# Performance work log

Hardware: AMD Instinct MI355X
Metric: run time of the kernel (lower is better)

The kernel has to match this reference:

```python
import math
import jax, jax.numpy as jnp
from jax import lax

D_MODEL = 1024
BATCH = 4
SEQ = 4096
DEPTH = 4

HEAD_DIM = 64
A_HEADS = 4
A_VDIM = 2 * HEAD_DIM
B_HEADS = 8
B_KV_HEADS = 2
B_WINDOW = 128
C_HEADS = 8
C_KV_HEADS = 2
CMP_BLOCK = 32
CMP_STRIDE = 16
CMP_HIDDEN = 256
SEL_BLOCK = 64
N_SELECT = 16
C_WINDOW = 512
MIX_WIDTH = B_HEADS * HEAD_DIM
N_BRANCH = 3
D_FF = 4 * D_MODEL
NUM_BUCKETS = 32
MAX_DISTANCE = 128
TOTAL_HEADS = A_HEADS + B_HEADS + C_HEADS
Q_BLOCK = 128
SEL_Q_BLOCK = 64
NEG_INF = -1e30
FORCE_BONUS = 1e4
EPS = 1e-6

SPLIT_SIZES = (
    A_HEADS * 2 * HEAD_DIM,
    A_HEADS * 2 * HEAD_DIM,
    A_HEADS * A_VDIM,
    B_HEADS * HEAD_DIM,
    B_KV_HEADS * HEAD_DIM,
    B_KV_HEADS * HEAD_DIM,
    C_HEADS * HEAD_DIM,
    6 * C_KV_HEADS * HEAD_DIM,
    C_HEADS * 3,
    N_BRANCH * D_MODEL,
)
IN_COLS = sum(SPLIT_SIZES)


def rms_norm(x, g):
    xf = x.astype(jnp.float32)
    y = xf * lax.rsqrt(jnp.mean(xf * xf, axis=-1, keepdims=True) + EPS)
    return (y * g.astype(jnp.float32)).astype(x.dtype)


def rel_bucket(dist):
    n = jnp.maximum(dist, 0)
    max_exact = NUM_BUCKETS // 2
    nf = jnp.maximum(n, 1).astype(jnp.float32)
    large = max_exact + (jnp.log(nf / max_exact) / math.log(MAX_DISTANCE / max_exact)
                         * (NUM_BUCKETS - max_exact)).astype(jnp.int32)
    large = jnp.minimum(large, NUM_BUCKETS - 1)
    return jnp.where(n < max_exact, n, large)


def diff_attention(q, k, v, lam, bias_tab):
    B, S, H, _, D = q.shape
    nb = S // Q_BLOCK
    scale = D ** -0.5
    k_pos = jnp.arange(S)
    qb = q.reshape(B, nb, Q_BLOCK, H, 2, D).transpose(1, 0, 2, 3, 4, 5)

    def block(args):
        i, qi = args
        q_pos = i * Q_BLOCK + jnp.arange(Q_BLOCK)
        dist = q_pos[:, None] - k_pos[None, :]
        mask = dist >= 0
        bias = bias_tab[rel_bucket(dist)].transpose(2, 0, 1).astype(jnp.float32)
        s = jnp.einsum('bqhcd,bkhcd->cbhqk', qi, k).astype(jnp.float32) * scale + bias
        p = jax.nn.softmax(jnp.where(mask, s, NEG_INF), axis=-1)
        w = p[0] - lam * p[1]
        return jnp.einsum('bhqk,bkhe->bqhe', w.astype(v.dtype), v)

    out = lax.map(block, (jnp.arange(nb), qb))
    return out.transpose(1, 0, 2, 3, 4).reshape(B, S, H, v.shape[-1])


def banded_attention(q, k, v, bias_tab, window, sink=None):
    B, S, H, D = q.shape
    G = k.shape[2]
    R = H // G
    nb = S // Q_BLOCK
    n_prev = -(-window // Q_BLOCK)
    kw = (n_prev + 1) * Q_BLOCK

    def band(t):
        tb = t.reshape(B, nb, Q_BLOCK, G, D)
        tb = jnp.pad(tb, ((0, 0), (n_prev, 0), (0, 0), (0, 0), (0, 0)))
        return jnp.concatenate([tb[:, j:j + nb] for j in range(n_prev + 1)], axis=2)

    kb, vb = band(k), band(v)
    qb = q.reshape(B, nb, Q_BLOCK, G, R, D)
    r = jnp.arange(Q_BLOCK)
    c = jnp.arange(kw)
    dist = n_prev * Q_BLOCK + r[:, None] - c[None, :]
    k_pos = (jnp.arange(nb)[:, None] - n_prev) * Q_BLOCK + c[None, :]
    mask = ((dist >= 0) & (dist < window))[None] & (k_pos >= 0)[:, None, :]
    bias = bias_tab[rel_bucket(dist)].reshape(Q_BLOCK, kw, G, R).transpose(2, 3, 0, 1).astype(jnp.float32)
    s = jnp.einsum('bnqgrd,bnkgd->bngrqk', qb, kb).astype(jnp.float32) * D ** -0.5 + bias
    s = jnp.where(mask[:, None, None], s, NEG_INF)
    if sink is None:
        p = jax.nn.softmax(s, axis=-1)
    else:
        sk = sink.astype(jnp.float32).reshape(G, R, 1, 1)
        m = jnp.maximum(jnp.max(s, axis=-1, keepdims=True), sk)
        e = jnp.exp(s - m)
        p = e / (jnp.sum(e, axis=-1, keepdims=True) + jnp.exp(sk - m))
    o = jnp.einsum('bngrqk,bnkgd->bnqgrd', p.astype(v.dtype), vb)
    return o.reshape(B, S, H, D)


def compress_blocks(t, pos, w1, w2):
    B, S, G, D = t.shape
    nc = (S - CMP_BLOCK) // CMP_STRIDE + 1
    idx = jnp.arange(nc)[:, None] * CMP_STRIDE + jnp.arange(CMP_BLOCK)[None, :]
    blocks = t[:, idx] + pos[None, None, :, None, :]
    flat = blocks.transpose(0, 1, 3, 2, 4).reshape(B, nc, G, CMP_BLOCK * D)
    return jax.nn.gelu(flat @ w1) @ w2


def nsa_attention(q, kc, vc, ks, vs, kw, vw, gates, bias_tab):
    B, S, H, D = q.shape
    G = ks.shape[2]
    R = H // G
    nc = kc.shape[1]
    scale = D ** -0.5
    qg = q.reshape(B, S, G, R, D)
    t_pos = jnp.arange(S)

    c_start = jnp.arange(nc) * CMP_STRIDE
    cmask = (c_start + CMP_BLOCK - 1)[None, :] <= t_pos[:, None]
    s = jnp.einsum('bsgrd,bcgd->bgrsc', qg, kc).astype(jnp.float32) * scale
    p_cmp = jnp.where(cmask, jax.nn.softmax(jnp.where(cmask, s, NEG_INF), axis=-1), 0.0)
    o_cmp = jnp.einsum('bgrsc,bcgd->bsgrd', p_cmp.astype(vc.dtype), vc).reshape(B, S, H, D)

    n_blk = S // SEL_BLOCK
    j_start = jnp.arange(n_blk) * SEL_BLOCK
    overlap = ((c_start[:, None] < j_start[None, :] + SEL_BLOCK)
               & (c_start[:, None] + CMP_BLOCK > j_start[None, :])).astype(jnp.float32)
    imp = jnp.einsum('bgrsc,cj->bgsj', p_cmp, overlap)
    cur = t_pos // SEL_BLOCK
    jj = jnp.arange(n_blk)
    valid = j_start[None, :] <= t_pos[:, None]
    forced = (jj[None, :] == 0) | (jj[None, :] == cur[:, None]) | (jj[None, :] == cur[:, None] - 1)
    score = jnp.where(valid, imp + jnp.where(forced, FORCE_BONUS, 0.0), NEG_INF)
    n_sel = min(N_SELECT, n_blk)
    _, sel_idx = lax.top_k(score, n_sel)

    kbk = ks.reshape(B, n_blk, SEL_BLOCK, G, D).transpose(0, 3, 1, 2, 4)
    vbk = vs.reshape(B, n_blk, SEL_BLOCK, G, D).transpose(0, 3, 1, 2, 4)
    nqb = S // SEL_Q_BLOCK
    qs = qg.reshape(B, nqb, SEL_Q_BLOCK, G, R, D).transpose(1, 0, 2, 3, 4, 5)
    idx_b = sel_idx.reshape(B, G, nqb, SEL_Q_BLOCK, n_sel).transpose(2, 0, 1, 3, 4)
    bi = jnp.arange(B)[:, None, None, None]
    gi = jnp.arange(G)[None, :, None, None]
    bias_g = bias_tab.reshape(NUM_BUCKETS, G, R).transpose(1, 0, 2)

    def sel_block(args):
        i, qi, ii = args
        kg = kbk[bi, gi, ii]
        vg = vbk[bi, gi, ii].reshape(B, G, SEL_Q_BLOCK, n_sel * SEL_BLOCK, D)
        q_pos = i * SEL_Q_BLOCK + jnp.arange(SEL_Q_BLOCK)
        k_pos = (ii[..., None] * SEL_BLOCK + jnp.arange(SEL_BLOCK)).reshape(B, G, SEL_Q_BLOCK, n_sel * SEL_BLOCK)
        dist = q_pos[None, None, :, None] - k_pos
        mask = dist >= 0
        bias = bias_g[gi, rel_bucket(dist)].transpose(0, 1, 4, 2, 3).astype(jnp.float32)
        s = jnp.einsum('bqgrd,bgqnkd->bgrqnk', qi, kg).reshape(B, G, R, SEL_Q_BLOCK, n_sel * SEL_BLOCK)
        s = s.astype(jnp.float32) * scale + bias
        p = jax.nn.softmax(jnp.where(mask[:, :, None], s, NEG_INF), axis=-1)
        return jnp.einsum('bgrqk,bgqkd->bqgrd', p.astype(vg.dtype), vg)

    o_sel = lax.map(sel_block, (jnp.arange(nqb), qs, idx_b))
    o_sel = o_sel.transpose(1, 0, 2, 3, 4, 5).reshape(B, S, H, D)

    o_win = banded_attention(q, kw, vw, bias_tab, C_WINDOW)

    g = jax.nn.sigmoid(gates.astype(jnp.float32)).astype(q.dtype)
    out = g[..., 0:1] * o_cmp + g[..., 1:2] * o_sel + g[..., 2:3] * o_win
    return out.reshape(B, S, H * D)


def setup_inputs(seed: int = 0) -> dict:
    key = jax.random.key(seed)
    ks = jax.random.split(key, 17)

    def nrm(k, shape, scale):
        return jax.random.normal(k, shape, jnp.float32) * scale

    return {
        'x': nrm(ks[0], (BATCH, SEQ, D_MODEL), 1.0),
        'w_in': nrm(ks[1], (DEPTH, D_MODEL, IN_COLS), D_MODEL ** -0.5),
        'qk_gain': 1.0 + nrm(ks[2], (DEPTH, 8, HEAD_DIM), 0.1),
        'diff_lambda': nrm(ks[3], (DEPTH, 4, HEAD_DIM), 0.1),
        'diff_subln': 1.0 + nrm(ks[4], (DEPTH, A_VDIM), 0.1),
        'sinks': nrm(ks[5], (DEPTH, B_HEADS), 0.5),
        'cmp_pos': nrm(ks[6], (DEPTH, 2, CMP_BLOCK, HEAD_DIM), 0.5),
        'cmp_w1': nrm(ks[7], (DEPTH, 2, CMP_BLOCK * HEAD_DIM, CMP_HIDDEN), (CMP_BLOCK * HEAD_DIM) ** -0.5),
        'cmp_w2': nrm(ks[8], (DEPTH, 2, CMP_HIDDEN, HEAD_DIM), CMP_HIDDEN ** -0.5),
        'w_branch': nrm(ks[9], (DEPTH, N_BRANCH, MIX_WIDTH, D_MODEL), MIX_WIDTH ** -0.5),
        'w_out': nrm(ks[10], (DEPTH, D_MODEL, D_MODEL), D_MODEL ** -0.5),
        'norm_mix': 1.0 + nrm(ks[11], (DEPTH, D_MODEL), 0.1),
        'norm_mlp': 1.0 + nrm(ks[12], (DEPTH, D_MODEL), 0.1),
        'w_up': nrm(ks[13], (DEPTH, D_MODEL, D_FF), D_MODEL ** -0.5),
        'w_down': nrm(ks[14], (DEPTH, D_FF, D_MODEL), D_FF ** -0.5),
        'rel_bias': nrm(ks[15], (NUM_BUCKETS, TOTAL_HEADS), 0.5),
    }


def reference(x, w_in, qk_gain, diff_lambda, diff_subln, sinks, cmp_pos, cmp_w1, cmp_w2,
              w_branch, w_out, norm_mix, norm_mlp, w_up, w_down, rel_bias):
    B, S, _ = x.shape
    points = []
    acc = 0
    for size in SPLIT_SIZES[:-1]:
        acc += size
        points.append(acc)
    bias_a = rel_bias[:, :A_HEADS]
    bias_b = rel_bias[:, A_HEADS:A_HEADS + B_HEADS]
    bias_c = rel_bias[:, A_HEADS + B_HEADS:]

    for layer in range(DEPTH):
        h = rms_norm(x, norm_mix[layer])
        proj = h @ w_in[layer]
        aq, ak, av, bq, bk, bv, cq, ckv, cg, mg = jnp.split(proj, points, axis=-1)
        gains = qk_gain[layer]

        aq = rms_norm(aq.reshape(B, S, A_HEADS, 2, HEAD_DIM), gains[0])
        ak = rms_norm(ak.reshape(B, S, A_HEADS, 2, HEAD_DIM), gains[1])
        av = av.reshape(B, S, A_HEADS, A_VDIM)
        lmb = diff_lambda[layer].astype(jnp.float32)
        lam_init = 0.8 - 0.6 * math.exp(-0.3 * layer)
        lam = jnp.exp(jnp.sum(lmb[0] * lmb[1])) - jnp.exp(jnp.sum(lmb[2] * lmb[3])) + lam_init
        oa = diff_attention(aq, ak, av, lam, bias_a)
        oa = (rms_norm(oa, diff_subln[layer]) * (1.0 - lam_init)).reshape(B, S, MIX_WIDTH)

        bq = rms_norm(bq.reshape(B, S, B_HEADS, HEAD_DIM), gains[2])
        bk = rms_norm(bk.reshape(B, S, B_KV_HEADS, HEAD_DIM), gains[3])
        bv = bv.reshape(B, S, B_KV_HEADS, HEAD_DIM)
        ob = banded_attention(bq, bk, bv, bias_b, B_WINDOW, sinks[layer]).reshape(B, S, MIX_WIDTH)

        cq = rms_norm(cq.reshape(B, S, C_HEADS, HEAD_DIM), gains[4])
        ckv = ckv.reshape(B, S, 6, C_KV_HEADS, HEAD_DIM)
        kc = rms_norm(compress_blocks(ckv[:, :, 0], cmp_pos[layer, 0], cmp_w1[layer, 0], cmp_w2[layer, 0]), gains[5])
        vc = compress_blocks(ckv[:, :, 1], cmp_pos[layer, 1], cmp_w1[layer, 1], cmp_w2[layer, 1])
        ksel = rms_norm(ckv[:, :, 2], gains[6])
        kwin = rms_norm(ckv[:, :, 4], gains[7])
        oc = nsa_attention(cq, kc, vc, ksel, ckv[:, :, 3], kwin, ckv[:, :, 5],
                           cg.reshape(B, S, C_HEADS, 3), bias_c)

        branches = jnp.stack([oa, ob, oc], axis=0)
# ... rest of the reference not shown
```

## Files before the change

### kernel.hip

```cpp
#include <hip/hip_runtime.h>
#include <hip/hip_cooperative_groups.h>
#include <cstdio>
namespace cg = cooperative_groups;

typedef unsigned short bf16_t;
using bf16x8 = __attribute__((ext_vector_type(8))) short;
using f32x16 = __attribute__((ext_vector_type(16))) float;
using u32x4 = __attribute__((ext_vector_type(4))) unsigned;
#define DI __device__ __forceinline__
#define MFMA32(a, b, c) __builtin_amdgcn_mfma_f32_32x32x16_bf16((a), (b), (c), 0, 0, 0)

constexpr int S_ = 4096, T_ = 16384, NL = 4;
constexpr int NIN = 6680, NINP = 6912;
constexpr int LDS_BYTES = 147456;
constexpr int NTHR = 512;
constexpr int LDT = 72;
constexpr int LDK1 = 1088, LDK4 = 4160;
constexpr int WT_E = 256 * LDT;

constexpr size_t SZ_WIN = (size_t)NINP * LDK1 * 2;
constexpr size_t SZ_WBR = (size_t)3 * 1024 * 512 * 2;
constexpr size_t SZ_WO = (size_t)1024 * LDK1 * 2;
constexpr size_t SZ_WUP = (size_t)4096 * LDK1 * 2;
constexpr size_t SZ_WDN = (size_t)1024 * LDK4 * 2;
// ... 805 lines not shown
      for (int i = 0; i < 16; ++i) {
        const int d = dt * 32 + 8 * (i >> 2) + 4 * lh + (i & 3);
        const float o = O[dt][i] * inv - lam * xbuf[(qs * 128 + d) * 32 + lr];
        O[dt][i] = o;
        ss += o * o;
      }
    ss += xor32(ss);
    const float r = rsqrtf(ss * (1.f / 128.f) + 1e-6f) * (1.f - li);
    const float* sub = p.diff_subln + layer * 128;
    bf16_t* dst = (dm ? (bf16_t*)(p.ws + WS_END) : aq) + (size_t)(b * S_ + qp) * 512 + h * 128;
#pragma unroll
    for (int dt = 0; dt < 4; ++dt)
#pragma unroll
      for (int qd = 0; qd < 4; ++qd) {
        const int d = dt * 32 + 8 * qd + 4 * lh;
        const float4 g4 = *(const float4*)(sub + d);
        *(uint2*)(dst + d) = make_uint2(pack2(O[dt][4 * qd] * r * g4.x, O[dt][4 * qd + 1] * r * g4.y),
                                        pack2(O[dt][4 * qd + 2] * r * g4.z, O[dt][4 * qd + 3] * r * g4.w));
      }
  }
}

struct KVRegs { u32x4 k0, v0; };
DI void kv_gload(KVRegs& r, const bf16_t* kg, size_t kld, const bf16_t* vg, size_t vld, int key0) {
  const int c0 = tidx();
  r.k0 = *(const u32x4*)(kg + (size_t)(key0 + (c0 >> 3)) * kld + (c0 & 7) * 8);
  r.v0 = *(const u32x4*)(vg + (size_t)(c0 >> 3) * vld + key0 + (c0 & 7) * 8);
}
DI void kv_lstore(const KVRegs& r, bf16_t* Kl, bf16_t* Vl) {
  const int c0 = tidx();
  *(u32x4*)(Kl + (c0 >> 3) * 72 + (c0 & 7) * 8) = r.k0;
  *(u32x4*)(Vl + (c0 >> 3) * 72 + (c0 & 7) * 8) = r.v0;
}

DI void task_attnB(const P& p, int layer, int task, bf16_t* sm, int dm) {
  const int tid = tidx(), lane = tid & 63, wv = tid >> 6, hr = wv & 3, qs = wv >> 2;
  const int lr = lane & 31, lh = lane >> 5;
  const int qb = 63 - (task >> 3), bg = task & 7, b = bg >> 1, g = bg & 1, head = g * 4 + hr;
  float* tabs = (float*)((unsigned char*)sm + 36864);
  __syncthreads();
  for (int i = tid; i < 4 * 129; i += NTHR) {
    const int r = i / 129, d = i % 129;
    tabs[r * 132 + d] = ((const float*)(p.ws + O_TABS))[(4 + g * 4 + r) * 132 + d];
  }
  const int q0 = qb * 64, qmin = q0 + qs * 32, qp = qmin + lr;
  bf16_t* bq = (bf16_t*)(p.ws + O_BQ);
  bf16x8 q[4];
  {
    const bf16_t* qptr = bq + (size_t)(b * S_ + qp) * 512 + head * 64 + lh * 8;
#pragma unroll
    for (int ks = 0; ks < 4; ++ks) q[ks] = *(const bf16x8*)(qptr + ks * 16);
  }
  f32x16 O[2];
#pragma unroll
  for (int dt = 0; dt < 2; ++dt)
#pragma unroll
    for (int i = 0; i < 16; ++i) O[dt][i] = 0.f;
  float m = p.sinks[layer * 8 + head] * LOG2E, l = lh == 0 ? 1.f : 0.f;
  const bf16_t* kg = (const bf16_t*)(p.ws + O_BK) + (size_t)b * S_ * 128 + g * 64;
  const bf16_t* vg = (const bf16_t*)(p.ws + O_BVT) + (size_t)((b * 2 + g) * 64) * S_;
  const int kt_lo = q0 >= 127 ? (q0 - 127) >> 6 : 0, kt_hi = qb;
  KVRegs R;
  kv_gload(R, kg, 128, vg, S_, kt_lo * 64);
  for (int kt = kt_lo; kt <= kt_hi; ++kt) {
    bf16_t* Kl = sm + (kt & 1) * 9216; bf16_t* Vl = Kl + 4608;
    kv_lstore(R, Kl, Vl);
    if (kt < kt_hi) kv_gload(R, kg, 128, vg, S_, (kt + 1) * 64);
    __syncthreads();
    if (kt * 64 <= qmin + 31 && kt * 64 + 63 + 127 >= qmin)
      attn_tile<2, 1, true>(Kl, 72, Vl, q, O, m, l, kt * 64, qp, 128, 0.f, tabs + hr * 132, true);
  }
  const float lt = l + xor32(l);
  const float inv = 1.f / lt;
  bf16_t* dst = (dm ? (bf16_t*)(p.ws + WS_END) : bq) + (size_t)(b * S_ + qp) * 512 + head * 64;
#pragma unroll
  for (int dt = 0; dt < 2; ++dt)
#pragma unroll
    for (int qd = 0; qd < 4; ++qd) {
      const int d = dt * 32 + 8 * qd + 4 * lh;
      *(uint2*)(dst + d) = make_uint2(pack2(O[dt][4 * qd] * inv, O[dt][4 * qd + 1] * inv),
                                      pack2(O[dt][4 * qd + 2] * inv, O[dt][4 * qd + 3] * inv));
    }
}

DI void phase2(const P& p, int layer, bf16_t* sm, unsigned* qhead, int dm = 0) {
  for (;;) {
    const int task = next_task(qhead, sm);
    if (task >= 16 + 512 + 512) break;
    if (task < 16) task_compress(p, layer, task, sm);
    else if (task < 16 + 512) task_attnA(p, layer, task - 16, sm, dm);
    else task_attnB(p, layer, task - 528, sm, dm);
  }
}

DI void task_nsa(const P& p, int layer, int task, bf16_t* sm, int dm) {
  const int tid = tidx(), lane = tid & 63, wv = tid >> 6, hr = wv & 3, qs = wv >> 2;
  const int lr = lane & 31, lh = lane >> 5;
  const int qb = 63 - (task >> 3), bg = task & 7, b = bg >> 1, g = bg & 1, head = g * 4 + hr;
  float* tabs = (float*)((unsigned char*)sm + 36864);
  float* cbuf = (float*)((unsigned char*)sm + 39168);
  unsigned long long* masks = (unsigned long long*)((unsigned char*)sm + 55808);
  float* outl = (float*)((unsigned char*)sm + 56320) + wv * 2048 + lane;
  int itc = 0;
  __syncthreads();
  for (int i = tid; i < 4 * 129; i += NTHR) {
    const int r = i / 129, d = i % 129;
    tabs[r * 132 + d] = ((const float*)(p.ws + O_TABS))[(12 + g * 4 + r) * 132 + d];
  }
  for (int i = tid; i < 64 * 65; i += NTHR) cbuf[i] = 0.f;
  const float* tab = tabs + hr * 132;
  const int q0 = qb * 64, qmin = q0 + qs * 32, ql = qs * 32 + lr, qp = q0 + ql;
  bf16_t* cq = (bf16_t*)(p.ws + O_CQ);
  bf16x8 q[4];
  {
    const bf16_t* qptr = cq + (size_t)(b * S_ + qp) * 512 + head * 64 + lh * 8;
#pragma unroll
    for (int ks = 0; ks < 4; ++ks) q[ks] = *(const bf16x8*)(qptr + ks * 16);
  }
  const float* cg = (const float*)(p.ws + O_CGS) + (size_t)(b * S_ + qp) * 24 + head * 3;
  const float g0 = cg[0], g1 = cg[1], g2 = cg[2];
  f32x16 O[2];
  KVRegs R;
  {
    int nct = (((q0 + 32) >> 4) + 1 + 63) >> 6; if (nct > 4) nct = 4;
    const bf16_t* kg = (const bf16_t*)(p.ws + O_KC) + (size_t)(b * 2 + g) * 256 * 64;
    const bf16_t* vg = (const bf16_t*)(p.ws + O_VCT) + (size_t)(b * 2 + g) * 64 * 256;
#pragma unroll
    for (int dt = 0; dt < 2; ++dt)
#pragma unroll
      for (int i = 0; i < 16; ++i) O[dt][i] = 0.f;
    float m = -1e30f, l = 0.f;
    kv_gload(R, kg, 64, vg, 256, 0);
    for (int ct = 0; ct < nct; ++ct, ++itc) {
      bf16_t* Kl = sm + (itc & 1) * 9216; bf16_t* Vl = Kl + 4608;
      kv_lstore(R, Kl, Vl);
      if (ct + 1 < nct) kv_gload(R, kg, 64, vg, 256, (ct + 1) * 64);
      __syncthreads();
      attn_tile<2, 2, true>(Kl, 72, Vl, q, O, m, l, ct * 64, qp, 0, 0.f, tab, true);
    }
    const float lt = l + xor32(l);
    const float inv = lt > 0.f ? 1.f / lt : 0.f;
    {
      const float sc = g0 * inv;
#pragma unroll
      for (int dt = 0; dt < 2; ++dt)
#pragma unroll
        for (int i = 0; i < 16; ++i) outl[(dt * 16 + i) * 64] = sc * O[dt][i];
    }
    float carry = 0.f;
    kv_gload(R, kg, 64, vg, 256, 0);
    for (int ct = 0; ct < nct; ++ct, ++itc) {
      bf16_t* Kl = sm + (itc & 1) * 9216; bf16_t* Vl = Kl + 4608;
      kv_lstore(R, Kl, Vl);
      if (ct + 1 < nct) kv_gload(R, kg, 64, vg, 256, (ct + 1) * 64);
      __syncthreads();
      float val[2][4];
#pragma unroll
      for (int st = 0; st < 2; ++st) {
        f32x16 s;
#pragma unroll
        for (int i = 0; i < 16; ++i) s[i] = 0.f;
#pragma unroll
        for (int ks = 0; ks < 4; ++ks) {
          bf16x8 kf = *(const bf16x8*)(Kl + (st * 32 + lr) * 72 + ks * 16 + lh * 8);
          s = MFMA32(kf, q[ks], s);
        }
        float pq[4], pl[4], other[4];
#pragma unroll
        for (int g4 = 0; g4 < 4; ++g4) {
          float sum = 0.f, last = 0.f;
#pragma unroll
          for (int e = 0; e < 4; ++e) {
            const int cc = ct * 64 + st * 32 + 8 * g4 + 4 * lh + e;
            const float pe = (16 * cc + 31 <= qp) ? ex2(s[4 * g4 + e] - m) * inv : 0.f;
            sum += pe; last = pe;
          }
          pq[g4] = sum; pl[g4] = last;
        }
#pragma unroll
        for (int g4 = 0; g4 < 4; ++g4) other[g4] = xor32(pl[g4]);
        val[st][0] = pq[0] + (lh ? other[0] : carry);
        val[st][1] = pq[1] + (lh ? other[1] : other[0]);
        val[st][2] = pq[2] + (lh ? other[2] : other[1]);
        val[st][3] = pq[3] + (lh ? other[3] : other[2]);
        carry = other[3];
      }
      for (int w = 0; w < 4; ++w) {
        if (hr == w) {
#pragma unroll
          for (int st = 0; st < 2; ++st)
#pragma unroll
            for (int g4 = 0; g4 < 4; ++g4) cbuf[(ct * 16 + st * 8 + 2 * g4 + lh) * 65 + ql] += val[st][g4];
        }
        __syncthreads();
      }
    }
  }
  __syncthreads();
  for (int qi = 0; qi < 8; ++qi) {
    const int qq = wv * 8 + qi, qpos = q0 + qq, j = lane, cur = qpos >> 6;
    const float imp = cbuf[j * 65 + qq];
    const bool valid = j <= cur;
    const bool forced = (j == 0) || (j == cur) || (j == cur - 1);
    const float score = valid ? imp + (forced ? 1e4f : 0.f) : -1e30f;
    int rank = 0;
#pragma unroll 4
    for (int jp = 0; jp < 64; ++jp) {
      const float sj = __int_as_float(__builtin_amdgcn_readlane(__float_as_int(score), jp));
      rank += ((sj > score) || (sj == score && jp < j)) ? 1 : 0;
    }
    const unsigned long long mk = __ballot(rank < 16);
    if (lane == 0) masks[qq] = mk;
  }
  __syncthreads();
  const unsigned long long mymask = masks[ql];
  unsigned long long un = 0ull;
  for (int i = 0; i < 64; ++i) un |= masks[i];
  {
    const int cmax = qb;
    unsigned long long todo = un & (cmax == 63 ? ~0ull : ((1ull << (cmax + 1)) - 1ull));
    const bf16_t* kg = (const bf16_t*)(p.ws + O_KS) + (size_t)b * S_ * 128 + g * 64;
    const bf16_t* vg = (const bf16_t*)(p.ws + O_VST) + (size_t)((b * 2 + g) * 64) * S_;
#pragma unroll
    for (int dt = 0; dt < 2; ++dt)
#pragma unroll
      for (int i = 0; i < 16; ++i) O[dt][i] = 0.f;
    float m = -1e30f, l = 0.f;
    kv_gload(R, kg, 128, vg, S_, (__ffsll((long long)todo) - 1) * 64);
    for (; todo; ++itc) {
      const int j = __ffsll((long long)todo) - 1;
      todo &= todo - 1ull;
      bf16_t* Kl = sm + (itc & 1) * 9216; bf16_t* Vl = Kl + 4608;
      kv_lstore(R, Kl, Vl);
      if (todo) kv_gload(R, kg, 128, vg, S_, (__ffsll((long long)todo) - 1) * 64);
      __syncthreads();
      const bool on = (mymask >> j) & 1ull;
      if (j * 64 <= qmin + 31 && __ballot(on)) {
        if (j * 64 + 63 + 128 <= qmin)
          attn_tile<2, 0, false>(Kl, 72, Vl, q, O, m, l, j * 64, qp, 0, tab[128], tab, on);
        else
          attn_tile<2, 1, false>(Kl, 72, Vl, q, O, m, l, j * 64, qp, 1 << 30, 0.f, tab, on);
      }
    }
    const float lt = l + xor32(l);
    const float inv = lt > 0.f ? 1.f / lt : 0.f;
    {
      const float sc = g1 * inv;
#pragma unroll
      for (int dt = 0; dt < 2; ++dt)
#pragma unroll
        for (int i = 0; i < 16; ++i) outl[(dt * 16 + i) * 64] += sc * O[dt][i];
    }
  }
  {
    const bf16_t* kg = (const bf16_t*)(p.ws + O_KW) + (size_t)b * S_ * 128 + g * 64;
    const bf16_t* vg = (const bf16_t*)(p.ws + O_VWT) + (size_t)((b * 2 + g) * 64) * S_;
#pragma unroll
    for (int dt = 0; dt < 2; ++dt)
#pragma unroll
      for (int i = 0; i < 16; ++i) O[dt][i] = 0.f;
    float m = -1e30f, l = 0.f;
    const int kt_lo = q0 >= 511 ? (q0 - 511) >> 6 : 0, kt_hi = qb;
    kv_gload(R, kg, 128, vg, S_, kt_lo * 64);
    for (int kt = kt_lo; kt <= kt_hi; ++kt, ++itc) {
      bf16_t* Kl = sm + (itc & 1) * 9216; bf16_t* Vl = Kl + 4608;
      kv_lstore(R, Kl, Vl);
      if (kt < kt_hi) kv_gload(R, kg, 128, vg, S_, (kt + 1) * 64);
      __syncthreads();
      if (kt * 64 <= qmin + 31 && kt * 64 + 63 + 511 >= qmin) {
        if (kt * 64 + 63 + 128 <= qmin && qmin + 31 - kt * 64 < 512)
          attn_tile<2, 0, true>(Kl, 72, Vl, q, O, m, l, kt * 64, qp, 0, tab[128], tab, true);
        else
          attn_tile<2, 1, true>(Kl, 72, Vl, q, O, m, l, kt * 64, qp, 512, 0.f, tab, true);
      }
    }
    const float lt = l + xor32(l);
    const float inv = 1.f / lt;
    {
      const float sc = g2 * inv;
#pragma unroll
      for (int dt = 0; dt < 2; ++dt)
#pragma unroll
        for (int i = 0; i < 16; ++i) O[dt][i] = outl[(dt * 16 + i) * 64] + sc * O[dt][i];
    }
  }
  bf16_t* dst = (dm ? (bf16_t*)(p.ws + WS_END) : cq) + (size_t)(b * S_ + qp) * 512 + head * 64;
#pragma unroll
  for (int dt = 0; dt < 2; ++dt)
#pragma unroll
    for (int qd = 0; qd < 4; ++qd) {
      const int d = dt * 32 + 8 * qd + 4 * lh;
      *(uint2*)(dst + d) = make_uint2(pack2(O[dt][4 * qd], O[dt][4 * qd + 1]), pack2(O[dt][4 * qd + 2], O[dt][4 * qd + 3]));
    }
}

DI void phase3(const P& p, int layer, bf16_t* sm, unsigned* qhead, int dm = 0) {
  for (;;) {
    const int task = next_task(qhead, sm);
    if (task >= 512) break;
    task_nsa(p, layer, task, sm, dm);
  }
}

DI void phase_merge(const P& p, int layer, bf16_t* sm, const Geo& ge) {
  const int tid = tidx(), lane = tid & 63, wv = tid >> 6, wn = wv & 1, wm = wv >> 1;
  const int lr = lane & 31, lh = lane >> 5;
  const bf16_t* W = (const bf16_t*)(p.ws + O_WBR + layer * SZ_WBR);
  const bf16_t* mgs = (const bf16_t*)(p.ws + O_MGS);
  bf16_t* z = (bf16_t*)(p.ws + O_Z);
  TileWalk tw(8, ge);
  int mt_, nt_;
  while (tw.next(mt_, nt_)) {
    unsigned zp[2][2][8];
#pragma unroll
    for (int a_ = 0; a_ < 2; ++a_)
#pragma unroll
      for (int b_ = 0; b_ < 2; ++b_)
#pragma unroll
        for (int i = 0; i < 8; ++i) zp[a_][b_][i] = 0u;
    for (int n3 = 0; n3 < 3; ++n3) {
      const bf16_t* X = (const bf16_t*)(p.ws + (n3 == 0 ? O_AQ : (n3 == 1 ? O_BQ : O_CQ)));
      f32x16 acc[2][2]; zero_acc(acc);
      gemm_mid(W + ((size_t)n3 * 1024 + nt_ * 128) * 512, 512, X, 512, 1 << 30, 64, 8, mt_ * 256, acc, sm);
#pragma unroll
      for (int mt = 0; mt < 2; ++mt) {
        const int m = mt_ * 256 + wm * 64 + mt * 32 + lr;
#pragma unroll
        for (int nt = 0; nt < 2; ++nt)
#pragma unroll
          for (int qd = 0; qd < 4; ++qd) {
            const int n = nt_ * 128 + wn * 64 + nt * 32 + 8 * qd + 4 * lh;
            const uint2 gq = *(const uint2*)(mgs + ((size_t)((n3 * 1024 + n) >> 2) * T_ + m) * 4);
            const unsigned z01 = zp[nt][mt][2 * qd], z23 = zp[nt][mt][2 * qd + 1];
            const float v0 = bf2f((bf16_t)(z01 & 0xffff)) + bf2f((bf16_t)(gq.x & 0xffff)) * acc[nt][mt][4 * qd];
            const float v1 = bf2f((bf16_t)(z01 >> 16)) + bf2f((bf16_t)(gq.x >> 16)) * acc[nt][mt][4 * qd + 1];
            const float v2 = bf2f((bf16_t)(z23 & 0xffff)) + bf2f((bf16_t)(gq.y & 0xffff)) * acc[nt][mt][4 * qd + 2];
            const float v3 = bf2f((bf16_t)(z23 >> 16)) + bf2f((bf16_t)(gq.y >> 16)) * acc[nt][mt][4 * qd + 3];
            zp[nt][mt][2 * qd] = pack2(v0, v1);
            zp[nt][mt][2 * qd + 1] = pack2(v2, v3);
          }
      }
    }
    bf16_t* stg = sm + wv * (64 * 72);
#pragma unroll
    for (int mt = 0; mt < 2; ++mt)
#pragma unroll
      for (int nt = 0; nt < 2; ++nt)
#pragma unroll
        for (int qd = 0; qd < 4; ++qd)
          *(uint2*)(stg + (mt * 32 + lr) * 72 + nt * 32 + 8 * qd + 4 * lh) = make_uint2(zp[nt][mt][2 * qd], zp[nt][mt][2 * qd + 1]);
#pragma unroll
    for (int it = 0; it < 8; ++it) {
      const int row = it * 8 + (lane >> 3), c16 = lane & 7;
      const u32x4 v = *(const u32x4*)(stg + row * 72 + c16 * 8);
      *(u32x4*)(z + (size_t)(mt_ * 256 + wm * 64 + row) * LDK1 + nt_ * 128 + wn * 64 + c16 * 8) = v;
    }
  }
}

DI void phase_resid(const P& p, const bf16_t* W, const bf16_t* X, int K, bf16_t* sm, const Geo& ge, bool last) {
  const int tid = tidx(), lane = tid & 63, wv = tid >> 6, wn = wv & 1, wm = wv >> 1;
  const int lr = lane & 31, lh = lane >> 5;
  bf16_t* xb = (bf16_t*)(p.ws + O_XB);
  float* part = (float*)(p.ws + O_PART);
  TileWalk tw(4, ge);
  int mt_, nt_;
  while (tw.next(mt_, nt_)) {
    f32x16 acc[4][2]; zero_acc8(acc);
    const int ldk = K + 64;
    gemm_wide(W + (size_t)nt_ * 256 * ldk, ldk, X + (size_t)mt_ * 256 * ldk, ldk, K / 64, acc, sm);
    float* stg = (float*)sm + wv * (64 * 68);
    const int m0w = mt_ * 256 + wm * 64, n0w = nt_ * 256 + wn * 128;
#pragma unroll
    for (int cp = 0; cp < 2; ++cp) {
#pragma unroll 4
      for (int it = 0; it < 8; ++it) {
        const int row = it * 8 + (lane >> 3), c8 = (lane & 7) * 8;
        const u32x4 raw = *(const u32x4*)(xb + (size_t)(m0w + row) * LDK1 + n0w + cp * 64 + c8);
        float* d = stg + row * 68 + c8;
        *(float4*)(d) = make_float4(__uint_as_float(raw[0] << 16), __uint_as_float(raw[0] & 0xffff0000u),
                                    __uint_as_float(raw[1] << 16), __uint_as_float(raw[1] & 0xffff0000u));
        *(float4*)(d + 4) = make_float4(__uint_as_float(raw[2] << 16), __uint_as_float(raw[2] & 0xffff0000u),
                                        __uint_as_float(raw[3] << 16), __uint_as_float(raw[3] & 0xffff0000u));
      }
#pragma unroll
      for (int mt = 0; mt < 2; ++mt) {
        float ss = 0.f;
#pragma unroll
        for (int nh = 0; nh < 2; ++nh)
#pragma unroll
          for (int qd = 0; qd < 4; ++qd) {
            const int nt = cp * 2 + nh;
            float4* sp = (float4*)(stg + (mt * 32 + lr) * 68 + nh * 32 + 8 * qd + 4 * lh);
            float4 v = *sp;
            v.x += acc[nt][mt][4 * qd]; v.y += acc[nt][mt][4 * qd + 1]; v.z += acc[nt][mt][4 * qd + 2]; v.w += acc[nt][mt][4 * qd + 3];
            *sp = v;
            ss += v.x * v.x + v.y * v.y + v.z * v.z + v.w * v.w;
          }
        ss += xor32(ss);
        if (lh == 0) part[(size_t)(m0w + mt * 32 + lr) * 16 + nt_ * 4 + wn * 2 + cp] = ss;
      }
#pragma unroll 4
      for (int it = 0; it < 16; ++it) {
        const int row = it * 4 + (lane >> 4), c4 = (lane & 15) * 4;
        const float4 v = *(const float4*)(stg + row * 68 + c4);
        if (last) *(float4*)(p.out + (size_t)(m0w + row) * 1024 + n0w + cp * 64 + c4) = v;
        *(uint2*)(xb + (size_t)(m0w + row) * LDK1 + n0w + cp * 64 + c4) = make_uint2(pack2(v.x, v.y), pack2(v.z, v.w));
      }
    }
  }
}

DI void phase_up(const P& p, int layer, bf16_t* sm, const Geo& ge) {
  const int tid = tidx(), lane = tid & 63, wv = tid >> 6, wn = wv & 1, wm = wv >> 1;
  const int lr = lane & 31, lh = lane >> 5;
  const bf16_t* W = (const bf16_t*)(p.ws + O_WUP + layer * SZ_WUP);
  const bf16_t* X = (const bf16_t*)(p.ws + O_XB);
  const float* part = (const float*)(p.ws + O_PART);
  bf16_t* u = (bf16_t*)(p.ws + O_U);
  TileWalk tw(16, ge);
  int mt_, nt_, mt_have = -1;
  float rs0 = 0.f, rs1 = 0.f;
  while (tw.next(mt_, nt_)) {
    if (mt_ != mt_have) {
      rs0 = row_rstd(part, mt_ * 256 + wm * 64 + lr);
      rs1 = row_rstd(part, mt_ * 256 + wm * 64 + 32 + lr);
      mt_have = mt_;
    }
    f32x16 acc[4][2]; zero_acc8(acc);
    gemm_wide(W + (size_t)nt_ * 256 * LDK1, LDK1, X + (size_t)mt_ * 256 * LDK1, LDK1, 16, acc, sm);
    bf16_t* stg = sm + wv * (64 * 136);
#pragma unroll
    for (int mt = 0; mt < 2; ++mt) {
      const float rs = mt ? rs1 : rs0;
#pragma unroll
      for (int nt = 0; nt < 4; ++nt)
#pragma unroll
        for (int qd = 0; qd < 4; ++qd) {
          const int n = nt_ * 256 + wn * 128 + nt * 32 + 8 * qd + 4 * lh;
          float a = fmaxf(acc[nt][mt][4 * qd] * rs, 0.f), b = fmaxf(acc[nt][mt][4 * qd + 1] * rs, 0.f);
          float c = fmaxf(acc[nt][mt][4 * qd + 2] * rs, 0.f), d = fmaxf(acc[nt][mt][4 * qd + 3] * rs, 0.f);
          *(uint2*)(stg + (mt * 32 + lr) * 136 + nt * 32 + 8 * qd + 4 * lh) = make_uint2(pack2(a * a, b * b), pack2(c * c, d * d));
        }
    }
    stage_rows_store(stg, u + nt_ * 256 + wn * 128, LDK4, mt_ * 256 + wm * 64);
  }
}

DI unsigned xcc_id() { return (unsigned)__builtin_amdgcn_s_getreg((3 << 11) | 20) & 0xFu; }
struct BarCtx { unsigned* base; unsigned xcc, xcnt, nxcc, gen; };
DI void gbar(BarCtx& c) {
  ++c.gen;
  asm volatile("s_waitcnt vmcnt(0) lgkmcnt(0)" ::: "memory");
  __syncthreads();
  if (threadIdx.x == 0) {
    const unsigned old = __hip_atomic_fetch_add(c.base + (16 + c.xcc) * 32, 1u, __ATOMIC_RELAXED, __HIP_MEMORY_SCOPE_AGENT);
    if (old % c.xcnt == c.xcnt - 1) {
      __builtin_amdgcn_fence(__ATOMIC_RELEASE, "agent");
      asm volatile("s_waitcnt vmcnt(0)" ::: "memory");
      const unsigned t = __hip_atomic_fetch_add(c.base + 32 * 32, 1u, __ATOMIC_RELAXED, __HIP_MEMORY_SCOPE_AGENT);
      if (t % c.nxcc == c.nxcc - 1) {
        for (unsigned i = 0; i < 16; ++i)
          __hip_atomic_store(c.base + (33 + i) * 32, c.gen, __ATOMIC_RELAXED, __HIP_MEMORY_SCOPE_AGENT);
      }
    }
    while (__hip_atomic_load(c.base + (33 + c.xcc) * 32, __ATOMIC_RELAXED, __HIP_MEMORY_SCOPE_AGENT) < c.gen) __builtin_amdgcn_s_sleep(1);
    __builtin_amdgcn_fence(__ATOMIC_ACQUIRE, "agent");
    asm volatile("s_waitcnt vmcnt(0)" ::: "memory");
  }
  __syncthreads();
}

__global__ void __launch_bounds__(512, 2) mega(P p) {
  extern __shared__ __attribute__((aligned(16))) unsigned char smraw[];
  bf16_t* sm = (bf16_t*)smraw;
  cg::grid_group grid = cg::this_grid();
  if (threadIdx.x == 0)
    ((unsigned*)smraw)[0] = __hip_atomic_fetch_add((unsigned*)(p.ws + O_BAR) + xcc_id() * 32, 1u, __ATOMIC_RELAXED, __HIP_MEMORY_SCOPE_AGENT);
  __syncthreads();
  const unsigned my_rank = (unsigned)__builtin_amdgcn_readfirstlane((int)((volatile unsigned*)smraw)[0]);
  __syncthreads();
#ifndef PHMASK
#define PHMASK 0xff
#endif
  if (PHMASK & 1) phase0(p, sm);
  grid.sync();
  BarCtx bc;
  bc.base = (unsigned*)(p.ws + O_BAR); bc.xcc = xcc_id(); bc.gen = 0;
  bc.xcnt = (unsigned)__builtin_amdgcn_readfirstlane((int)__hip_atomic_load(bc.base + bc.xcc * 32, __ATOMIC_RELAXED, __HIP_MEMORY_SCOPE_AGENT));
  bc.nxcc = 0;
  for (unsigned i = 0; i < 16; ++i) bc.nxcc += __hip_atomic_load(bc.base + i * 32, __ATOMIC_RELAXED, __HIP_MEMORY_SCOPE_AGENT) ? 1u : 0u;
  bc.nxcc = (unsigned)__builtin_amdgcn_readfirstlane((int)bc.nxcc);
  unsigned hi_cnt = 0;
  for (unsigned i = 8; i < 16; ++i) hi_cnt += __hip_atomic_load(bc.base + i * 32, __ATOMIC_RELAXED, __HIP_MEMORY_SCOPE_AGENT);
  hi_cnt = (unsigned)__builtin_amdgcn_readfirstlane((int)hi_cnt);
  Geo ge;
  if (bc.nxcc == 8 && hi_cnt == 0) { ge.xcd = (int)bc.xcc; ge.loc = (int)my_rank; ge.nloc = (int)bc.xcnt; }
  else { ge.xcd = blockIdx.x & 7; ge.loc = blockIdx.x >> 3; ge.nloc = gridDim.x >> 3; }
  unsigned* qheads = bc.base + 64 * 32;
  for (int layer = 0; layer < NL; ++layer) {
    if (PHMASK & 2) phase_inproj(p, layer, sm, ge);
    gbar(bc);
    if (PHMASK & 4) phase2(p, layer, sm, qheads + (layer * 2) * 32);
    gbar(bc);
    if (PHMASK & 8) phase3(p, layer, sm, qheads + (layer * 2 + 1) * 32);
    gbar(bc);
    if (PHMASK & 16) phase_merge(p, layer, sm, ge);
    gbar(bc);
    if (PHMASK & 32) phase_resid(p, (const bf16_t*)(p.ws + O_WO + layer * SZ_WO), (const bf16_t*)(p.ws + O_Z), 1024, sm, ge, false);
    gbar(bc);
    if (PHMASK & 64) phase_up(p, layer, sm, ge);
    gbar(bc);
    if (PHMASK & 128) phase_resid(p, (const bf16_t*)(p.ws + O_WDN + layer * SZ_WDN), (const bf16_t*)(p.ws + O_U), 4096, sm, ge, layer == NL - 1);
    gbar(bc);
  }
}

extern "C" void kernel_launch(void* const* d_in, const int* in_sizes, int n_in, void* d_out, int out_size, void* d_ws,
                              size_t ws_size, hipStream_t stream) {
  static int grid_blocks = 0;
  if (!grid_blocks) {
    int dev = 0, cus = 0, per_cu = 0;
    (void)hipGetDevice(&dev);
    (void)hipDeviceGetAttribute(&cus, hipDeviceAttributeMultiprocessorCount, dev);
    (void)hipFuncSetAttribute((const void*)mega, hipFuncAttributeMaxDynamicSharedMemorySize, LDS_BYTES);
    (void)hipOccupancyMaxActiveBlocksPerMultiprocessor(&per_cu, (const void*)mega, NTHR, LDS_BYTES);
    if (per_cu < 1) per_cu = 1;
    if (per_cu > 1) per_cu = 1;
    grid_blocks = cus * per_cu;
    if (ws_size < WS_END) fprintf(stderr, "workspace too small: %zu < %zu\n", ws_size, (size_t)WS_END);
  }
  P p{};
  p.x = (const float*)d_in[0]; p.w_in = (const float*)d_in[1]; p.qk_gain = (const float*)d_in[2];
  p.diff_lambda = (const float*)d_in[3]; p.diff_subln = (const float*)d_in[4]; p.sinks = (const float*)d_in[5];
  p.cmp_pos = (const float*)d_in[6]; p.cmp_w1 = (const float*)d_in[7]; p.cmp_w2 = (const float*)d_in[8];
  p.w_branch = (const float*)d_in[9]; p.w_out = (const float*)d_in[10]; p.norm_mix = (const float*)d_in[11];
  p.norm_mlp = (const float*)d_in[12]; p.w_up = (const float*)d_in[13]; p.w_down = (const float*)d_in[14];
  p.rel_bias = (const float*)d_in[15];
  p.out = (float*)d_out; p.ws = (unsigned char*)d_ws;
  (void)hipMemsetAsync((unsigned char*)d_ws + O_BAR, 0, 80 * 128, stream);
  void* args[] = {&p};
  hipError_t e = hipLaunchCooperativeKernel((const void*)mega, dim3(grid_blocks), dim3(NTHR), args, LDS_BYTES, stream);
  if (e != hipSuccess) fprintf(stderr, "cooperative launch failed: %s (grid %d)\n", hipGetErrorString(e), grid_blocks);
}
```

Before: 5.534 ms.

## Merge attention and NSA phases into one task queue with compress-done flag

Fuses phase2 (compression, differential attention, banded attention) and phase3 (NSA) into a single dynamic task queue, which removes one grid-wide barrier per layer. NSA tasks wait on an atomic counter that the 16 compression tasks increment, so they can start as soon as compression finishes while A/B tasks fill the gap. The cdone counter reuses the layer's second queue-head slot, and its correctness depends on that slot being zeroed and on the release/acquire fences. Spinning workgroups could idle if NSA tasks are dequeued before compression completes.

```diff
diff --git a/kernel.hip b/kernel.hip
--- a/kernel.hip
+++ b/kernel.hip
@@ -1131,6 +1131,33 @@
   }
 }
 
+DI void phase23(const P& p, int layer, bf16_t* sm, unsigned* qhead, unsigned* cdone) {
+  for (;;) {
+    const int task = next_task(qhead, sm);
+    if (task >= 16 + 512 + 512 + 512) break;
+    if (task < 16) {
+      task_compress(p, layer, task, sm);
+      asm volatile("s_waitcnt vmcnt(0) lgkmcnt(0)" ::: "memory");
+      __syncthreads();
+      if (threadIdx.x == 0) {
+        __builtin_amdgcn_fence(__ATOMIC_RELEASE, "agent");
+        asm volatile("s_waitcnt vmcnt(0)" ::: "memory");
+        __hip_atomic_fetch_add(cdone, 1u, __ATOMIC_RELAXED, __HIP_MEMORY_SCOPE_AGENT);
+      }
+    } else if (task < 16 + 512) task_attnA(p, layer, task - 16, sm, 0);
+    else if (task < 1040) task_attnB(p, layer, task - 528, sm, 0);
+    else {
+      if (threadIdx.x == 0) {
+        while (__hip_atomic_load(cdone, __ATOMIC_RELAXED, __HIP_MEMORY_SCOPE_AGENT) < 16u) __builtin_amdgcn_s_sleep(2);
+        __builtin_amdgcn_fence(__ATOMIC_ACQUIRE, "agent");
+        asm volatile("s_waitcnt vmcnt(0)" ::: "memory");
+      }
+      __syncthreads();
+      task_nsa(p, layer, task - 1040, sm, 0);
+    }
+  }
+}
+
 DI void phase_merge(const P& p, int layer, bf16_t* sm, const Geo& ge) {
   const int tid = tidx(), lane = tid & 63, wv = tid >> 6, wn = wv & 1, wm = wv >> 1;
   const int lr = lane & 31, lh = lane >> 5;
@@ -1330,9 +1357,7 @@
   for (int layer = 0; layer < NL; ++layer) {
     if (PHMASK & 2) phase_inproj(p, layer, sm, ge);
     gbar(bc);
-    if (PHMASK & 4) phase2(p, layer, sm, qheads + (layer * 2) * 32);
-    gbar(bc);
-    if (PHMASK & 8) phase3(p, layer, sm, qheads + (layer * 2 + 1) * 32);
+    phase23(p, layer, sm, qheads + (layer * 2) * 32, qheads + (layer * 2 + 1) * 32);
     gbar(bc);
     if (PHMASK & 16) phase_merge(p, layer, sm, ge);
     gbar(bc);
```

New measurement: 5.506 ms. Within noise of the previous version (-0.5%).
